# Kernel tuning notes

Measured on AMD Instinct MI355X. Metric: run time of the kernel, lower is better.

## Reference

```python
"""Hybrid bidirectional encoder block with two parallel token mixers merged by learned gates.

Before the first layer, 16 learned meta tokens are prepended to every sequence.
Each layer runs two sub-layers:
  1. Mixer. RMSNorm, then ONE combined input projection whose columns are split
     between a bidirectional multi-scale retention branch (RetNet, chunkwise
     recurrent form, one scan per direction) and a multi-head latent attention
     branch (DeepSeek-V3 MLA with low-rank q / kv compression and a decoupled
     shared rotary key). Each branch is projected to D_MODEL, the branches are
     merged by per-channel sigmoid gates computed from the same normalised
     input, and ONE output projection follows. Residual add.
  2. Channel mixer. RMSNorm, dense SwiGLU FFN, residual add.
A final RMSNorm is applied and the meta positions are dropped.

Inputs:  x (BATCH, SEQ, D_MODEL) float32, plus parameters (per-layer ones stacked
         with a leading DEPTH axis).
Output:  (BATCH, SEQ, D_MODEL).
"""
import jax, jax.numpy as jnp
from jax import lax
import numpy as np

D_MODEL = 1024
BATCH = 4
SEQ = 8192
DEPTH = 1

N_META = 16
CHUNK = 128
META_PAD = (-N_META) % CHUNK
RET_HEADS = 8
RET_DK = 64
RET_DV = 128
RET_QK_W = RET_HEADS * RET_DK
RET_V_W = RET_HEADS * RET_DV
MLA_HEADS = 8
MLA_Q_RANK = 384
MLA_KV_RANK = 256
MLA_NOPE = 64
MLA_ROPE = 32
MLA_DV = 64
MLA_QK = MLA_NOPE + MLA_ROPE
D_FF = ((-(-8 * D_MODEL // 3) + 255) // 256) * 256
ROPE_BASE = 10000.0
RMS_EPS = 1e-6
GN_EPS = 1e-5

SPLIT_SIZES = (RET_QK_W, RET_QK_W, RET_V_W, RET_V_W, MLA_Q_RANK, MLA_KV_RANK, MLA_ROPE, D_MODEL, D_MODEL)
SPLIT_IDX = tuple(int(s) for s in np.cumsum(SPLIT_SIZES)[:-1])
D_IN = int(sum(SPLIT_SIZES))


def _rmsnorm(x, w):
    xf = x.astype(jnp.float32)
    y = xf * lax.rsqrt(jnp.mean(xf * xf, axis=-1, keepdims=True) + RMS_EPS)
    return (y * w.astype(jnp.float32)).astype(x.dtype)


def _rope_tables(pos, dim):
    half = dim // 2
    inv = ROPE_BASE ** (-jnp.arange(half, dtype=jnp.float32) / half)
    ang = pos.astype(jnp.float32)[:, None] * inv[None, :]
    return jnp.cos(ang), jnp.sin(ang)


def _apply_rope(x, cos, sin):
    half = x.shape[-1] // 2
    xf = x.astype(jnp.float32)
    x1, x2 = xf[..., :half], xf[..., half:]
    return jnp.concatenate([x1 * cos - x2 * sin, x1 * sin + x2 * cos], axis=-1).astype(x.dtype)


def _retention_dir(q, k, v, log_gamma, inclusive):
    """Left-to-right chunkwise retention. q, k: (B, Lp, H, dk); v: (B, Lp, H, dv).
    o_i = sum_{j<=i (or j<i)} gamma^(i-j) (q_i . k_j) v_j, Lp a multiple of CHUNK."""
    B, Lp, H, dk = q.shape
    dv = v.shape[-1]
    n = Lp // CHUNK
    qc = q.reshape(B, n, CHUNK, H, dk)
    kc = k.reshape(B, n, CHUNK, H, dk)
    vc = v.reshape(B, n, CHUNK, H, dv)
    lg = log_gamma.astype(jnp.float32)
    idx = jnp.arange(CHUNK, dtype=jnp.float32)
    rel = idx[:, None] - idx[None, :]
    mask = rel >= 0 if inclusive else rel > 0
    dmask = jnp.exp(jnp.where(mask[None], lg[:, None, None] * rel[None], -jnp.inf)).astype(q.dtype)
    scores = jnp.einsum('bnihd,bnjhd->bnhij', qc, kc) * dmask
    inner = jnp.einsum('bnhij,bnjhe->bnihe', scores, vc)
    w_k = jnp.exp(lg[None, :] * (CHUNK - 1 - idx)[:, None]).astype(q.dtype)
    incr = jnp.einsum('bnjhd,jh,bnjhe->nbhde', kc, w_k, vc)
    g_chunk = jnp.exp(lg * CHUNK).astype(incr.dtype)[None, :, None, None]

    def step(state, u):
        return g_chunk * state + u, state

    state0 = jnp.zeros((B, H, dk, dv), incr.dtype)
    _, states_prev = lax.scan(step, state0, incr)
    w_q = jnp.exp(lg[None, :] * (idx + 1.0)[:, None]).astype(q.dtype)
    cross = jnp.einsum('bnihd,ih,nbhde->bnihe', qc, w_q, states_prev)
    return (inner + cross).reshape(B, Lp, H, dv)


def _bidir_retention(q, k, v, decay_f, decay_b):
    """Forward scan (j <= i, decay gamma_f) + backward scan (j > i, decay gamma_b)."""
    lg_f = -jnp.exp(decay_f.astype(jnp.float32))
    lg_b = -jnp.exp(decay_b.astype(jnp.float32))
    pad = ((0, 0), (META_PAD, 0), (0, 0), (0, 0))
    qp, kp, vp = jnp.pad(q, pad), jnp.pad(k, pad), jnp.pad(v, pad)
    fwd = _retention_dir(qp, kp, vp, lg_f, True)
    bwd = jnp.flip(_retention_dir(jnp.flip(qp, 1), jnp.flip(kp, 1), jnp.flip(vp, 1), lg_b, False), 1)
    return (fwd + bwd)[:, META_PAD:]


def _head_group_norm(y, w):
    B, L, H, dv = y.shape
    yf = y.astype(jnp.float32)
    mu = jnp.mean(yf, axis=-1, keepdims=True)
    var = jnp.mean(jnp.square(yf - mu), axis=-1, keepdims=True)
    yn = ((yf - mu) * lax.rsqrt(var + GN_EPS)).reshape(B, L, H * dv)
    return (yn * w.astype(jnp.float32)).astype(y.dtype)


def _mla_attention(q_nope, q_rope, k_nope, k_rope, v):
    """Bidirectional softmax attention over all keys, swept in CHUNK-query blocks.
    q_nope (B,L,H,64), q_rope (B,L,H,32), k_nope (B,L,H,64), k_rope (B,L,32) shared, v (B,L,H,64)."""
    B, L, H, _ = q_nope.shape
    Lp = L + META_PAD
    nb = Lp // CHUNK
    scale = MLA_QK ** -0.5

    def to_blocks(t):
        t = jnp.pad(t, ((0, 0), (META_PAD, 0), (0, 0), (0, 0)))
        return t.reshape(B, nb, CHUNK, H, t.shape[-1]).swapaxes(0, 1)

    def attend(qb):
        qn, qr = qb
        s = jnp.einsum('bqhd,bkhd->bhqk', qn, k_nope) + jnp.einsum('bqhr,bkr->bhqk', qr, k_rope)
        p = jax.nn.softmax(s.astype(jnp.float32) * scale, axis=-1).astype(v.dtype)
        return jnp.einsum('bhqk,bkhd->bqhd', p, v)

    out = lax.map(attend, (to_blocks(q_nope), to_blocks(q_rope)))
    return out.swapaxes(0, 1).reshape(B, Lp, H, MLA_DV)[:, META_PAD:]


def _mixer(u, w_in, decay_f, decay_b, gn_w, w_ret_out, q_norm_w, w_uq, kv_norm_w, w_uk, w_uv,
           w_mla_out, w_o, ret_cos, ret_sin, mla_cos, mla_sin):
    B, L, _ = u.shape
    proj = u @ w_in
    rq, rk, rv, rg, a_cq, a_ckv, a_kr, a_gret, a_gmla = jnp.split(proj, SPLIT_IDX, axis=-1)

    rq = _apply_rope(rq.reshape(B, L, RET_HEADS, RET_DK), ret_cos[:, None, :], ret_sin[:, None, :])
    rk = _apply_rope(rk.reshape(B, L, RET_HEADS, RET_DK), ret_cos[:, None, :], ret_sin[:, None, :]) * (RET_DK ** -0.5)
    rv = rv.reshape(B, L, RET_HEADS, RET_DV)
    y_ret = _head_group_norm(_bidir_retention(rq, rk, rv, decay_f, decay_b), gn_w)
    y_ret = (jax.nn.silu(rg) * y_ret) @ w_ret_out

    c_q = _rmsnorm(a_cq, q_norm_w)
    q = (c_q @ w_uq).reshape(B, L, MLA_HEADS, MLA_QK)
    q_nope = q[..., :MLA_NOPE]
    q_rope = _apply_rope(q[..., MLA_NOPE:], mla_cos[:, None, :], mla_sin[:, None, :])
    c_kv = _rmsnorm(a_ckv, kv_norm_w)
    k_nope = (c_kv @ w_uk).reshape(B, L, MLA_HEADS, MLA_NOPE)
    v = (c_kv @ w_uv).reshape(B, L, MLA_HEADS, MLA_DV)
    k_rope = _apply_rope(a_kr, mla_cos, mla_sin)
    y_mla = _mla_attention(q_nope, q_rope, k_nope, k_rope, v).reshape(B, L, MLA_HEADS * MLA_DV) @ w_mla_out

    merged = jax.nn.sigmoid(a_gret) * y_ret + jax.nn.sigmoid(a_gmla) * y_mla
    return merged @ w_o


def _swiglu(u, w_gate, w_up, w_down):
    return (jax.nn.silu(u @ w_gate) * (u @ w_up)) @ w_down


def setup_inputs(seed: int = 0) -> dict:
    key = jax.random.key(seed)
    ks = jax.random.split(key, 24)
    f32 = jnp.float32

    def nrm(k, shape, fan_in):
        return jax.random.normal(k, shape, f32) * (fan_in ** -0.5)

    def gain(k, shape):
        return 1.0 + 0.02 * jax.random.normal(k, shape, f32)

    h_idx = jnp.arange(RET_HEADS, dtype=f32)
    gamma = 1.0 - 2.0 ** (-5.0 - h_idx)
    decay_base = jnp.log(-jnp.log(gamma))
    return {
        'x': jax.random.normal(ks[0], (BATCH, SEQ, D_MODEL), f32),
        'meta_tokens': jax.random.normal(ks[1], (N_META, D_MODEL), f32),
        'norm_mix_w': gain(ks[2], (DEPTH, D_MODEL)),
        'w_in': nrm(ks[3], (DEPTH, D_MODEL, D_IN), D_MODEL),
        'ret_decay_fwd': decay_base[None] + 0.05 * jax.random.normal(ks[4], (DEPTH, RET_HEADS), f32),
        'ret_decay_bwd': decay_base[None] + 0.05 * jax.random.normal(ks[5], (DEPTH, RET_HEADS), f32),
        'ret_gn_w': gain(ks[6], (DEPTH, RET_V_W)),
        'w_ret_out': nrm(ks[7], (DEPTH, RET_V_W, D_MODEL), RET_V_W),
        'mla_q_norm_w': gain(ks[8], (DEPTH, MLA_Q_RANK)),
        'w_uq': nrm(ks[9], (DEPTH, MLA_Q_RANK, MLA_HEADS * MLA_QK), MLA_Q_RANK),
        'mla_kv_norm_w': gain(ks[10], (DEPTH, MLA_KV_RANK)),
        'w_uk': nrm(ks[11], (DEPTH, MLA_KV_RANK, MLA_HEADS * MLA_NOPE), MLA_KV_RANK),
        'w_uv': nrm(ks[12], (DEPTH, MLA_KV_RANK, MLA_HEADS * MLA_DV), MLA_KV_RANK),
        'w_mla_out': nrm(ks[13], (DEPTH, MLA_HEADS * MLA_DV, D_MODEL), MLA_HEADS * MLA_DV),
        'w_o': nrm(ks[14], (DEPTH, D_MODEL, D_MODEL), D_MODEL),
        'norm_ffn_w': gain(ks[15], (DEPTH, D_MODEL)),
        'w_ffn_gate': nrm(ks[16], (DEPTH, D_MODEL, D_FF), D_MODEL),
        'w_ffn_up': nrm(ks[17], (DEPTH, D_MODEL, D_FF), D_MODEL),
        'w_ffn_down': nrm(ks[18], (DEPTH, D_FF, D_MODEL), D_FF),
        'norm_final_w': gain(ks[19], (D_MODEL,)),
    }


def reference(x, meta_tokens, norm_mix_w, w_in, ret_decay_fwd, ret_decay_bwd, ret_gn_w, w_ret_out,
              mla_q_norm_w, w_uq, mla_kv_norm_w, w_uk, w_uv, w_mla_out, w_o, norm_ffn_w,
              w_ffn_gate, w_ffn_up, w_ffn_down, norm_final_w):
    B, S, D = x.shape
    L = S + N_META
    meta = jnp.broadcast_to(meta_tokens.astype(x.dtype)[None], (B, N_META, D))
    h = jnp.concatenate([meta, x], axis=1)
    pos = jnp.arange(L)
    ret_cos, ret_sin = _rope_tables(pos, RET_DK)
    mla_cos, mla_sin = _rope_tables(pos, MLA_ROPE)
    for l in range(DEPTH):
        h = h + _mixer(_rmsnorm(h, norm_mix_w[l]), w_in[l], ret_decay_fwd[l], ret_decay_bwd[l], ret_gn_w[l],
                       w_ret_out[l], mla_q_norm_w[l], w_uq[l], mla_kv_norm_w[l], w_uk[l], w_uv[l],
                       w_mla_out[l], w_o[l], ret_cos, ret_sin, mla_cos, mla_sin)
        h = h + _swiglu(_rmsnorm(h, norm_ffn_w[l]), w_ffn_gate[l], w_ffn_up[l], w_ffn_down[l])
    h = _rmsnorm(h, norm_final_w)
    return h[:, N_META:]
```

## Files before the change

### kernel.hip

```cpp
#include <hip/hip_runtime.h>
#include <hip/hip_cooperative_groups.h>
#include <stdint.h>
#include <cstdio>
namespace cg = cooperative_groups;

#ifndef MULTI_LAUNCH
#define MULTI_LAUNCH 0
#endif

typedef unsigned short u16;
typedef __attribute__((ext_vector_type(8))) short bf16x8;
typedef __attribute__((ext_vector_type(16))) float f32x16;
typedef __attribute__((ext_vector_type(4))) unsigned u32x4;
typedef __attribute__((ext_vector_type(2))) unsigned u32x2;
typedef __attribute__((ext_vector_type(2))) float f32x2;
typedef __attribute__((ext_vector_type(2))) __bf16 bf16x2v;

#define DI __device__ __forceinline__
#define MFMA32(a, b, c) __builtin_amdgcn_mfma_f32_32x32x16_bf16((a), (b), (c), 0, 0, 0)

constexpr int M = 32768;
constexpr int MT = 33024;
constexpr int NTHR = 512;
constexpr int SEQ = 8192;
// ... 903 lines not shown
#pragma unroll
    for (int eb = 0; eb < 4; ++eb)
#pragma unroll
      for (int g4 = 0; g4 < 4; ++g4) {
        u32x2* gp = (u32x2*)(grow + eb * 32 + 8 * g4 + 4 * hh);
        const u32x2 gv = *gp;
        const float y0 = (O[eb][4 * g4] - mu) * rstd * bflo(gv[0]);
        const float y1 = (O[eb][4 * g4 + 1] - mu) * rstd * bfhi(gv[0]);
        const float y2 = (O[eb][4 * g4 + 2] - mu) * rstd * bflo(gv[1]);
        const float y3 = (O[eb][4 * g4 + 3] - mu) * rstd * bfhi(gv[1]);
        u32x2 o = {pack2(y0, y1), pack2(y2, y3)};
        *gp = o;
        __builtin_amdgcn_sched_barrier(0);
      }
  }
}

DI void phase_mla_proj(const Params& p, char* smem) {
  char* ws = p.ws;
  const u16* KR = (const u16*)(ws + OFF_KR);
  u16* Q = (u16*)(ws + OFF_Q);
  u16* Kb = (u16*)(ws + OFF_K);
  u16* VT = (u16*)(ws + OFF_VT);
  u16* KM = (u16*)(ws + OFF_KM);
  u16* VM = (u16*)(ws + OFF_VM);
  const float2* TM = (const float2*)(ws + OFF_TMLA);
  const int tid = otid(), lane = tid & 63, wave = tid >> 6;
  const int wm = wave >> 1, wn = wave & 1, r = lane & 31, hh = lane >> 5;
  float* sRS = (float*)(smem + 133120);
  const float QSCALE = 0.10206207261596577f * 1.4426950408889634f;
  bool staged = false;
  for (int t = vbid(); t < 128 * 6; t += gridDim.x) {
    int mt, nt;
    tile_map(t, 128, 6, mt, nt);
    const int m0 = mt * 256, n0 = nt * 128;
    const u16 *nA = nullptr, *nB = nullptr;
    if (t + (int)gridDim.x < 128 * 6) {
      int mt2, nt2;
      tile_map(t + gridDim.x, 128, 6, mt2, nt2);
      nA = (const u16*)(ws + OFF_CQ) + (size_t)mt2 * 256 * 384; nB = (const u16*)(ws + OFF_WUQ) + (size_t)nt2 * 128 * 384;
    }
    RAW_BARRIER();
    if (tid < 256) {
      const float* ss = (const float*)(ws + OFF_SSQ) + (size_t)(m0 + tid) * 4;
      sRS[tid] = rsqrtf((ss[0] + ss[1] + ss[2]) * (1.f / 384.f) + 1e-6f) * QSCALE;
    }
    f32x16 acc[2][2];
#pragma unroll
    for (int mi = 0; mi < 2; ++mi)
#pragma unroll
      for (int ni = 0; ni < 2; ++ni) zero_acc(acc[mi][ni]);
    gemm_core<2>((const u16*)(ws + OFF_CQ) + (size_t)m0 * 384, 384, (const u16*)(ws + OFF_WUQ) + (size_t)n0 * 384, 384, 384, acc, smem, staged, nA, 384, nB, 384);
    staged = nA != nullptr;
    const int col0 = n0 + wn * 64;
    const int rl0 = wm * 64;
    if (col0 < 512) {
      u16* qbase = Q + (size_t)(m0 + rl0 + 4 * hh) * 768 + (col0 >> 6) * 96 + r;
#pragma unroll
      for (int mi = 0; mi < 2; ++mi)
#pragma unroll
        for (int i = 0; i < 16; ++i) {
          const int rlc = mi * 32 + (i & 3) + 8 * (i >> 2);
          const float rs = sRS[rl0 + 4 * hh + rlc];
          qbase[rlc * 768] = f2bf(acc[mi][0][i] * rs);
          qbase[rlc * 768 + 32] = f2bf(acc[mi][1][i] * rs);
        }
    } else {
      const int g = (col0 - 512) >> 6;
      const int head = 2 * g + (r >> 4), j = r & 15;
      u16* qbase = Q + (size_t)(m0 + rl0 + 4 * hh) * 768 + head * 96 + 64 + j;
#pragma unroll
      for (int mi = 0; mi < 2; ++mi)
#pragma unroll
        for (int i = 0; i < 16; ++i) {
          const int rlc = mi * 32 + (i & 3) + 8 * (i >> 2);
          const int rl = rl0 + 4 * hh + rlc;
          const float rs = sRS[rl];
          const float2 cs = TM[row_pos(m0 + rl) * 16 + j];
          const float x1 = acc[mi][0][i] * rs, x2 = acc[mi][1][i] * rs;
          qbase[rlc * 768] = f2bf(x1 * cs.x - x2 * cs.y);
          qbase[rlc * 768 + 16] = f2bf(x1 * cs.y + x2 * cs.x);
        }
    }
  }
  staged = false;
  for (int t = vbid(); t < 128 * 8; t += gridDim.x) {
    int mt, nt;
    tile_map(t, 128, 8, mt, nt);
    const int m0 = mt * 256, n0 = nt * 128;
    const u16 *nA = nullptr, *nB = nullptr;
    if (t + (int)gridDim.x < 128 * 8) {
      int mt2, nt2;
      tile_map(t + gridDim.x, 128, 8, mt2, nt2);
      nA = (const u16*)(ws + OFF_CKV) + (size_t)mt2 * 256 * 256; nB = (const u16*)(ws + OFF_WUKV) + (size_t)nt2 * 128 * 256;
    }
    RAW_BARRIER();
    if (tid < 256) {
      const float* ss = (const float*)(ws + OFF_SSKV) + (size_t)(m0 + tid) * 4;
      sRS[tid] = rsqrtf((ss[0] + ss[1]) * (1.f / 256.f) + 1e-6f);
    }
    f32x16 acc[2][2];
#pragma unroll
    for (int mi = 0; mi < 2; ++mi)
#pragma unroll
      for (int ni = 0; ni < 2; ++ni) zero_acc(acc[mi][ni]);
    gemm_core<2>((const u16*)(ws + OFF_CKV) + (size_t)m0 * 256, 256, (const u16*)(ws + OFF_WUKV) + (size_t)n0 * 256, 256, 256, acc, smem, staged, nA, 256, nB, 256);
    staged = nA != nullptr;
    const int col0 = n0 + wn * 64;
    const int rl0 = wm * 64;
    const int bb = m0 >> 13, key0 = m0 & (SEQ - 1);
    if (col0 < 512) {
      u16* kbase = Kb + ((size_t)(bb * 8 + (col0 >> 6)) * SEQ + key0 + rl0 + 4 * hh) * 96 + r;
#pragma unroll
      for (int mi = 0; mi < 2; ++mi)
#pragma unroll
        for (int i = 0; i < 16; ++i) {
          const int rlc = mi * 32 + (i & 3) + 8 * (i >> 2);
          const float rs = sRS[rl0 + 4 * hh + rlc];
          kbase[rlc * 96] = f2bf(acc[mi][0][i] * rs);
          kbase[rlc * 96 + 32] = f2bf(acc[mi][1][i] * rs);
        }
    } else {
      u16* vhead = VT + (size_t)(bb * 8 + ((col0 - 512) >> 6)) * 64 * SEQ;
#pragma unroll
      for (int mi = 0; mi < 2; ++mi) {
        const int rlm = rl0 + mi * 32;
        const float4 rsa = *(const float4*)(sRS + rlm + 4 * hh), rsb = *(const float4*)(sRS + rlm + 8 + 4 * hh);
        const float4 rsc = *(const float4*)(sRS + rlm + 16 + 4 * hh), rsd = *(const float4*)(sRS + rlm + 24 + 4 * hh);
        const float rsv[16] = {rsa.x, rsa.y, rsa.z, rsa.w, rsb.x, rsb.y, rsb.z, rsb.w, rsc.x, rsc.y, rsc.z, rsc.w, rsd.x, rsd.y, rsd.z, rsd.w};
#pragma unroll
        for (int ni = 0; ni < 2; ++ni) {
          float v[16];
#pragma unroll
          for (int i = 0; i < 16; ++i) v[i] = acc[mi][ni][i] * rsv[i];
          store_tokblk(vhead + ((size_t)((key0 + rlm) >> 3) * 64 + ni * 32 + r) * 8, 64, v, hh);
        }
      }
    }
  }
  {
    const int gtid = blockIdx.x * NTHR + tid, gthreads = gridDim.x * NTHR;
    const u16* CKV = (const u16*)(ws + OFF_CKV);
    const u16* WUKV = (const u16*)(ws + OFF_WUKV);
    const float* SSKV = (const float*)(ws + OFF_SSKV);
    for (int idx = gtid; idx < 64 * 1024; idx += gthreads) {
      const int row = idx >> 10, n = idx & 1023;
      float v = 0.f;
      if (row < 16) {
        const u32x4* a = (const u32x4*)(CKV + (size_t)(M + row) * 256);
        const u32x4* w = (const u32x4*)(WUKV + (size_t)n * 256);
        float acc = 0.f;
        for (int k = 0; k < 32; ++k) {
          const u32x4 av = a[k], wv = w[k];
#pragma unroll
          for (int j = 0; j < 4; ++j) acc += bflo(av[j]) * bflo(wv[j]) + bfhi(av[j]) * bfhi(wv[j]);
        }
        const float* ss = SSKV + (size_t)(M + row) * 4;
        v = acc * rsqrtf((ss[0] + ss[1]) * (1.f / 256.f) + 1e-6f);
      }
      if (n < 512) KM[(size_t)((n >> 6) * 64 + row) * 96 + (n & 63)] = f2bf(v);
      else VM[(size_t)((n - 512) >> 6) * 64 * 64 + ((size_t)(row >> 3) * 64 + ((n - 512) & 63)) * 8 + (row & 7)] = f2bf(v);
    }
  }
  {
    const int gtid = blockIdx.x * NTHR + tid, gthreads = gridDim.x * NTHR;
    const int total = (M + 64) * 8 * 4;
    for (int idx = gtid; idx < total; idx += gthreads) {
      const int c = idx & 3, head = (idx >> 2) & 7, row = idx >> 5;
      const u32x4 v = *(const u32x4*)(KR + (size_t)row * 32 + c * 8);
      if (row < M) {
        const int bb = row >> 13, key = row & (SEQ - 1);
        *(u32x4*)(Kb + ((size_t)(bb * 8 + head) * SEQ + key) * 96 + 64 + c * 8) = v;
      } else {
        *(u32x4*)(KM + (size_t)(head * 64 + (row - M)) * 96 + 64 + c * 8) = v;
      }
    }
  }
}

DI void phase_attn(const Params& p, char* smem) {
  char* ws = p.ws;
  const u16* Q = (const u16*)(ws + OFF_Q);
  const u16* Kb = (const u16*)(ws + OFF_K);
  const u16* VT = (const u16*)(ws + OFF_VT);
  const u16* KM = (const u16*)(ws + OFF_KM);
  const u16* VM = (const u16*)(ws + OFF_VM);
  u16* AO = (u16*)(ws + OFF_AO);
  char* sK0 = smem;
  char* sK1 = smem + 12288;
  char* sV0 = smem + 24576;
  char* sV1 = smem + 32768;
  const int tid = otid(), lane = tid & 63, wave = tid >> 6;
  const int r = lane & 31, hh = lane >> 5;
  const int r_sw = (r & 0x13) | ((r & 4) << 1) | ((r & 8) >> 1);
  const int kw0 = (tid / 12) * 192 + (((tid % 12) ^ (((tid / 12) >> 2) & 3)) << 4);
  const int ci1 = tid + 512;
  const int kw1 = (ci1 / 12) * 192 + (((ci1 % 12) ^ (((ci1 / 12) >> 2) & 3)) << 4);
  const int vw = (tid & 63) * 128 + (((tid >> 6) ^ (((tid & 63) >> 1) & 7)) << 4);
  const bool k2 = tid < 256;
  const int grp = __builtin_amdgcn_readfirstlane(wave) >> 2;
  const int kr0 = r_sw * 192, kr1 = (32 + r_sw) * 192, ksw = (r_sw >> 2) & 3;
  const int vr0 = r * 128, vr1 = (32 + r) * 128, vsw = (r >> 1) & 7;
  const u32x4 ones_u = {0x3F803F80u, 0x3F803F80u, 0x3F803F80u, 0x3F803F80u};
  const bf16x8 ones = __builtin_bit_cast(bf16x8, ones_u);
  for (int item = vbid(); item < 32 * 32; item += gridDim.x) {
    const int qb = item & 31, bh = item >> 5;
    const int b = bh >> 3, h = bh & 7;
    const int qrow = b * SEQ + qb * 256 + wave * 32 + r;
    bf16x8 qf[6];
#pragma unroll
    for (int s = 0; s < 6; ++s) qf[s] = *(const bf16x8*)(Q + (size_t)qrow * 768 + h * 96 + (2 * s + hh) * 8);
    const u16* Kg = Kb + (size_t)bh * SEQ * 96;
    const u16* Vg = VT + (size_t)bh * 64 * SEQ;
    const u16* Kmeta = KM + (size_t)h * 64 * 96;
    const u16* Vmeta = VM + (size_t)h * 64 * 64;
    f32x16 O[2], negm;
    zero_acc(O[0]); zero_acc(O[1]); zero_acc(negm);
    float mrun = 0.f, lrun = 0.f;
    u32x4 rk0, rk1, rv;
#define A_LOADK(T, RK0, RK1)                                                        \
  if ((T) <= 128) {                                                                 \
    const u16* ks_ = (T) == 128 ? Kmeta : Kg + (size_t)(T) * 64 * 96;               \
    RK0 = *(const u32x4*)(ks_ + (size_t)tid * 8);                                   \
    if (k2) RK1 = *(const u32x4*)(ks_ + (size_t)(tid + 512) * 8);                   \
  }
#define A_LOADV(T, RV)                                                              \
  if ((T) <= 128) {                                                                 \
    const u16* vs_ = (T) == 128 ? Vmeta : Vg + (size_t)(T) * 4096;                  \
    RV = *(const u32x4*)(vs_ + (size_t)tid * 8);                                    \
  }
#define A_WRITEK(DST, RK0, RK1) { *(u32x4*)((DST) + kw0) = RK0; if (k2) *(u32x4*)((DST) + kw1) = RK1; }
#define A_WRITEV(DST, RV) { *(u32x4*)((DST) + vw) = RV; }
#define A_QK(S, KB, MREF)                                                           \
  {                                                                                 \
    MREF = mrun;                                                                    \
    _Pragma("unroll") for (int s = 0; s < 6; ++s) {                                 \
      const int co_ = (((2 * s + hh) ^ ksw) << 4);                                  \
      const bf16x8 a0_ = *(const bf16x8*)((KB) + kr0 + co_);                        \
      const bf16x8 a1_ = *(const bf16x8*)((KB) + kr1 + co_);                        \
      if (s == 0) {                                                                 \
        S[0] = MFMA32(a0_, qf[s], negm);                                            \
        S[1] = MFMA32(a1_, qf[s], negm);                                            \
      } else {                                                                      \
        S[0] = MFMA32(a0_, qf[s], S[0]);                                            \
        S[1] = MFMA32(a1_, qf[s], S[1]);                                            \
      }                                                                             \
    }                                                                               \
  }
#define A_SOFTMAX_PV(S, VB, MASKED, MREF, FIRST)                                    \
  {                                                                                 \
    if (MASKED) {                                                                   \
      _Pragma("unroll") for (int i = 0; i < 16; ++i) { if (i >= 8) S[0][i] = -INFINITY; S[1][i] = -INFINITY; }  \
    }                                                                               \
    float mx_ = S[0][0];                                                            \
    _Pragma("unroll") for (int i = 1; i < 16; ++i) mx_ = fmaxf(mx_, S[0][i]);       \
    _Pragma("unroll") for (int i = 0; i < 16; ++i) mx_ = fmaxf(mx_, S[1][i]);       \
    mx_ = fmaxf(mx_, __shfl_xor(mx_, 32));                                          \
    const float d_ = MREF - mrun;                                                   \
    const float cand_ = mx_ + d_;                                                   \
    const bool upd_ = (FIRST) || cand_ > 8.f;                                       \
    if (__builtin_amdgcn_ballot_w64(upd_ || d_ != 0.f) != 0) {                      \
      const float mnew_ = upd_ ? mrun + cand_ : mrun;                               \
      const float shift_ = MREF - mnew_;                                            \
      const float alpha_ = (FIRST) ? 1.f : __builtin_amdgcn_exp2f(mrun - mnew_);    \
      mrun = mnew_;                                                                 \
      _Pragma("unroll") for (int i = 0; i < 16; ++i) {                              \
        O[0][i] *= alpha_; O[1][i] *= alpha_;                                       \
        S[0][i] += shift_; S[1][i] += shift_;                                       \
      }                                                                             \
      lrun *= alpha_;                                                               \
      _Pragma("unroll") for (int i = 0; i < 16; ++i) negm[i] = -mnew_;              \
    }                                                                               \
    _Pragma("unroll") for (int sp = 0; sp < 4; ++sp) {                              \
      const int mb = sp >> 1, t_ = sp & 1;                                          \
      u32x4 pf_;                                                                    \
      float e_[8];                                                                  \
      _Pragma("unroll") for (int q = 0; q < 8; ++q) { e_[q] = __builtin_amdgcn_exp2f(S[mb][8 * t_ + q]); lrun += e_[q]; }  \
      pf_[0] = pack2(e_[0], e_[1]); pf_[1] = pack2(e_[2], e_[3]);                   \
      pf_[2] = pack2(e_[4], e_[5]); pf_[3] = pack2(e_[6], e_[7]);                   \
      const int co_ = (((2 * sp + hh) ^ vsw) << 4);                                 \
      const bf16x8 v0_ = *(const bf16x8*)((VB) + vr0 + co_);                        \
      const bf16x8 v1_ = *(const bf16x8*)((VB) + vr1 + co_);                        \
      const bf16x8 pb_ = __builtin_bit_cast(bf16x8, pf_);                           \
      O[0] = MFMA32(v0_, pb_, O[0]);                                                \
      O[1] = MFMA32(v1_, pb_, O[1]);                                                \
    }                                                                               \
  }
#define A_STEP(J, SCUR, MCUR, SNEXT, MNEXT, KW, VW, KR, VR, RK0, RK1, RV)           \
  {                                                                                 \
    A_WRITEK(KW, RK0, RK1)                                                          \
    A_LOADK((J) + 3, RK0, RK1)                                                      \
    __builtin_amdgcn_sched_barrier(0);                                              \
    __builtin_amdgcn_s_setprio(1);                                                  \
    A_QK(SNEXT, KR, MNEXT)                                                          \
    __builtin_amdgcn_s_setprio(0);                                                  \
    RAW_BARRIER();                                                                  \
    A_WRITEV(VW, RV)                                                                \
    A_LOADV((J) + 2, RV)                                                            \
    __builtin_amdgcn_sched_barrier(0);                                              \
    A_SOFTMAX_PV(SCUR, VR, false, MCUR, (J) == 0)                                   \
    RAW_BARRIER();                                                                  \
  }
    __syncthreads();
    {
      u32x4 tk0, tk1;
      A_LOADK(0, rk0, rk1) A_LOADV(0, rv) A_LOADK(1, tk0, tk1)
      A_WRITEK(sK0, rk0, rk1) A_WRITEV(sV0, rv)
      A_LOADK(2, rk0, rk1) A_LOADV(1, rv)
      A_WRITEK(sK1, tk0, tk1)
    }
    __syncthreads();
    f32x16 SA[2], SB[2];
    float mrefA, mrefB;
    A_QK(SA, sK0, mrefA)
    RAW_BARRIER();
    if (grp == 1) __builtin_amdgcn_s_barrier();
    for (int j = 0; j < 128; j += 2) {
      A_STEP(j, SA, mrefA, SB, mrefB, sK0, sV1, sK1, sV0, rk0, rk1, rv)
      A_STEP(j + 1, SB, mrefB, SA, mrefA, sK1, sV0, sK0, sV1, rk0, rk1, rv)
    }
    RAW_BARRIER();
    A_SOFTMAX_PV(SA, sV0, true, mrefA, false)
    if (grp == 0) RAW_BARRIER();
#undef A_LOADK
#undef A_LOADV
#undef A_WRITEK
#undef A_WRITEV
#undef A_QK
#undef A_SOFTMAX_PV
#undef A_STEP
    lrun += __shfl_xor(lrun, 32);
    const float inv = 1.f / lrun;
    u16* dst = AO + (size_t)qrow * 512 + h * 64;
#pragma unroll
    for (int dvb = 0; dvb < 2; ++dvb)
#pragma unroll
      for (int g4 = 0; g4 < 4; ++g4) {
        u32x2 o = {pack2(O[dvb][4 * g4] * inv, O[dvb][4 * g4 + 1] * inv), pack2(O[dvb][4 * g4 + 2] * inv, O[dvb][4 * g4 + 3] * inv)};
        *(u32x2*)(dst + dvb * 32 + 8 * g4 + 4 * hh) = o;
      }
  }
}

DI void phase_merge(const Params& p, char* smem) {
  char* ws = p.ws;
  const u16* YR = (const u16*)(ws + OFF_RG);
  const u16* AO = (const u16*)(ws + OFF_AO);
  const u16* GRET = (const u16*)(ws + OFF_GRET);
  const u16* GMLA = (const u16*)(ws + OFF_GMLA);
  const u16* WRET = (const u16*)(ws + OFF_WRET);
  const u16* WMLA = (const u16*)(ws + OFF_WMLA);
  u16* MG = (u16*)(ws + OFF_MG);
  const int tid = otid(), lane = tid & 63, wave = tid >> 6;
  const int wm = wave >> 1, wn = wave & 1, r = lane & 31, hh = lane >> 5;
  bool staged = false;
  for (int t = vbid(); t < 128 * 8; t += gridDim.x) {
    int mt, nt;
    tile_map(t, 128, 8, mt, nt);
    const int m0 = mt * 256, n0 = nt * 128;
    const u16 *nA = nullptr, *nB = nullptr;
    if (t + (int)gridDim.x < 128 * 8) {
      int mt2, nt2;
      tile_map(t + gridDim.x, 128, 8, mt2, nt2);
      nA = YR + (size_t)mt2 * 256 * 1024; nB = WRET + (size_t)nt2 * 128 * 1024;
    }
    f32x16 a1[2][2], a2[2][2];
#pragma unroll
    for (int mi = 0; mi < 2; ++mi)
#pragma unroll
      for (int ni = 0; ni < 2; ++ni) { zero_acc(a1[mi][ni]); zero_acc(a2[mi][ni]); }
    gemm_core<2>(YR + (size_t)m0 * 1024, 1024, WRET + (size_t)n0 * 1024, 1024, 1024, a1, smem, staged,
                 AO + (size_t)m0 * 512, 512, WMLA + (size_t)n0 * 512, 512);
    gemm_core<2>(AO + (size_t)m0 * 512, 512, WMLA + (size_t)n0 * 512, 512, 512, a2, smem, true, nA, 1024, nB, 1024);
    staged = nA != nullptr;
    {
      const int R = (m0 + wm * 64) >> 6, C0 = (n0 + wn * 64) >> 5;
#pragma unroll
      for (int mi = 0; mi < 2; ++mi) {
#pragma unroll
        for (int ni = 0; ni < 2; ++ni) {
          const size_t go = ((((size_t)R * 32 + C0 + ni) * 2 + mi) * 64 + lane) * 16;
          const u32x4 g0 = *(const u32x4*)(GRET + go), g1 = *(const u32x4*)(GRET + go + 8);
          const u32x4 h0 = *(const u32x4*)(GMLA + go), h1 = *(const u32x4*)(GMLA + go + 8);
          u16* mrow = MG + (size_t)(m0 + wm * 64 + mi * 32 + 4 * hh) * 1024 + n0 + wn * 64 + ni * 32 + r;
#pragma unroll
          for (int i = 0; i < 16; ++i) {
            const unsigned gu = i < 8 ? g0[i >> 1] : g1[(i - 8) >> 1];
            const unsigned hu = i < 8 ? h0[i >> 1] : h1[(i - 8) >> 1];
            const float gr = (i & 1) ? bfhi(gu) : bflo(gu);
            const float gm = (i & 1) ? bfhi(hu) : bflo(hu);
            mrow[(size_t)((i & 3) + 8 * (i >> 2)) * 1024] = f2bf(gr * a1[mi][ni][i] + gm * a2[mi][ni][i]);
          }
        }
        __builtin_amdgcn_sched_barrier(0);
      }
    }
  }
}

DI void phase_wo(const Params& p, char* smem) {
  char* ws = p.ws;
  const u16* MG = (const u16*)(ws + OFF_MG);
  const u16* WO = (const u16*)(ws + OFF_WO);
  u16* H1B = (u16*)(ws + OFF_H1B);
  float* SS1 = (float*)(ws + OFF_SS1);
  const int tid = otid(), lane = tid & 63, wave = tid >> 6;
  const int wm = wave >> 1, wn = wave & 1, r = lane & 31, hh = lane >> 5;
  bool staged = false;
  for (int t = vbid(); t < 128 * 4; t += gridDim.x) {
    int mt, nt;
    tile_map(t, 128, 4, mt, nt);
    const int m0 = mt * 256, n0 = nt * 256;
    const u16 *nA = nullptr, *nB = nullptr;
    if (t + (int)gridDim.x < 128 * 4) {
      int mt2, nt2;
      tile_map(t + gridDim.x, 128, 4, mt2, nt2);
      nA = MG + (size_t)mt2 * 256 * 1024; nB = WO + (size_t)nt2 * 256 * 1024;
    }
    f32x16 acc[2][4];
#pragma unroll
    for (int mi = 0; mi < 2; ++mi)
#pragma unroll
      for (int ni = 0; ni < 4; ++ni) zero_acc(acc[mi][ni]);
    gemm8<false>(MG + (size_t)m0 * 1024, 1024, WO + (size_t)n0 * 1024, 1024, 1024, acc, smem);
    const int col0 = n0 + wn * 128;
#pragma unroll
    for (int mi = 0; mi < 2; ++mi) {
#pragma unroll
      for (int i = 0; i < 16; ++i) {
        const int row = m0 + wm * 64 + mi * 32 + crow(i, hh);
#pragma unroll
        for (int ni = 0; ni < 4; ++ni) {
          const size_t o = (size_t)row * 1024 + col0 + ni * 32 + r;
          const float v = p.x[o] + acc[mi][ni][i];
          acc[mi][ni][i] = v;
          H1B[o] = f2bf(v);
        }
      }
      __builtin_amdgcn_sched_barrier(0);
    }
    rowss_partial<4>(acc, smem, SS1, 8, col0 >> 7, m0, true);
  }
}

DI void phase_gu(const Params& p, char* smem) {
  char* ws = p.ws;
  const u16* H1B = (const u16*)(ws + OFF_H1B);
  const u16* WGU = (const u16*)(ws + OFF_WGU);
  const float* SS1 = (const float*)(ws + OFF_SS1);
  u16* ACT = (u16*)(ws + OFF_ACT);
  float* sRS = (float*)(smem + 133120);
  const int tid = otid(), lane = tid & 63, wave = tid >> 6;
  const int wm = wave >> 1, wn = wave & 1, r = lane & 31, hh = lane >> 5;
  constexpr int NT = 5632 / 256;
  bool staged = false;
  for (int t = vbid(); t < 128 * NT; t += gridDim.x) {
    int mt, nt;
    tile_map(t, 128, NT, mt, nt);
    const int m0 = mt * 256, n0 = nt * 256;
    const u16 *nA = nullptr, *nB = nullptr;
    if (t + (int)gridDim.x < 128 * NT) {
      int mt2, nt2;
      tile_map(t + gridDim.x, 128, NT, mt2, nt2);
      nA = H1B + (size_t)mt2 * 256 * 1024; nB = WGU + (size_t)nt2 * 256 * 1024;
    }
    RAW_BARRIER();
    if (tid < 256) {
      const float4 a = *(const float4*)(SS1 + (size_t)(m0 + tid) * 8), b = *(const float4*)(SS1 + (size_t)(m0 + tid) * 8 + 4);
      sRS[tid] = rsqrtf((a.x + a.y + a.z + a.w + b.x + b.y + b.z + b.w) * (1.f / 1024.f) + 1e-6f);
    }
    f32x16 acc[2][4];
#pragma unroll
    for (int mi = 0; mi < 2; ++mi)
#pragma unroll
      for (int ni = 0; ni < 4; ++ni) zero_acc(acc[mi][ni]);
    gemm8<true>(H1B + (size_t)m0 * 1024, 1024, WGU + (size_t)n0 * 1024, 1024, 1024, acc, smem);
    const int col0 = n0 + wn * 128;
#pragma unroll
    for (int mi = 0; mi < 2; ++mi) {
      const int rl = wm * 64 + mi * 32 + r;
      const float rs = sRS[rl];
      u16* arow = ACT + (size_t)(m0 + rl) * DFF + (col0 >> 1);
#pragma unroll
      for (int gi = 0; gi < 2; ++gi) {
        float v[16];
#pragma unroll
        for (int i = 0; i < 16; ++i) v[i] = siluf_(acc[mi][2 * gi][i] * rs) * (acc[mi][2 * gi + 1][i] * rs);
        store_block32(arow + gi * 32, v, hh);
      }
    }
  }
}

DI void phase_down(const Params& p, char* smem) {
  char* ws = p.ws;
  const u16* ACT = (const u16*)(ws + OFF_ACT);
  const u16* WD = (const u16*)(ws + OFF_WD);
  const u16* H1B = (const u16*)(ws + OFF_H1B);
  const int tid = otid(), lane = tid & 63, wave = tid >> 6;
  const int wm = wave >> 1, wn = wave & 1, r = lane & 31, hh = lane >> 5;
  bool staged = false;
  for (int t = vbid(); t < 128 * 4; t += gridDim.x) {
    int mt, nt;
    tile_map(t, 128, 4, mt, nt);
    const int m0 = mt * 256, n0 = nt * 256;
    const u16 *nA = nullptr, *nB = nullptr;
    if (t + (int)gridDim.x < 128 * 4) {
      int mt2, nt2;
      tile_map(t + gridDim.x, 128, 4, mt2, nt2);
      nA = ACT + (size_t)mt2 * 256 * DFF; nB = WD + (size_t)nt2 * 256 * DFF;
    }
    f32x16 acc[2][4];
#pragma unroll
    for (int mi = 0; mi < 2; ++mi)
#pragma unroll
      for (int ni = 0; ni < 4; ++ni) zero_acc(acc[mi][ni]);
    gemm8<false>(ACT + (size_t)m0 * DFF, DFF, WD + (size_t)n0 * DFF, DFF, DFF, acc, smem);
    const int col0 = n0 + wn * 128;
#pragma unroll
    for (int mi = 0; mi < 2; ++mi) {
#pragma unroll
      for (int i = 0; i < 16; ++i) {
        const int row = m0 + wm * 64 + mi * 32 + crow(i, hh);
#pragma unroll
        for (int ni = 0; ni < 4; ++ni) {
          const size_t o = (size_t)row * 1024 + col0 + ni * 32 + r;
          p.out[o] = bf2f(H1B[o]) + acc[mi][ni][i];
        }
      }
      __builtin_amdgcn_sched_barrier(0);
    }
  }
}

DI void phase_final(const Params& p) {
  const int gtid = blockIdx.x * NTHR + threadIdx.x, gthreads = gridDim.x * NTHR;
  const int lane = threadIdx.x & 63;
  const int gwave = gtid >> 6, nwaves = gthreads >> 6;
  float4 w[4];
#pragma unroll
  for (int q = 0; q < 4; ++q) w[q] = *(const float4*)(p.norm_final_w + q * 256 + lane * 4);
  for (int row0 = gwave * 4; row0 < M; row0 += nwaves * 4) {
    float4 v[4][4];
#pragma unroll
    for (int k = 0; k < 4; ++k)
#pragma unroll
      for (int q = 0; q < 4; ++q) v[k][q] = *(const float4*)(p.out + (size_t)(row0 + k) * 1024 + q * 256 + lane * 4);
#pragma unroll
    for (int k = 0; k < 4; ++k) {
      float ss = 0.f;
#pragma unroll
      for (int q = 0; q < 4; ++q) ss += v[k][q].x * v[k][q].x + v[k][q].y * v[k][q].y + v[k][q].z * v[k][q].z + v[k][q].w * v[k][q].w;
      ss = wave_sum(ss);
      const float rs = rsqrtf(ss * (1.f / 1024.f) + 1e-6f);
#pragma unroll
      for (int q = 0; q < 4; ++q) {
        float4 o = make_float4(v[k][q].x * rs * w[q].x, v[k][q].y * rs * w[q].y, v[k][q].z * rs * w[q].z, v[k][q].w * rs * w[q].w);
        *(float4*)(p.out + (size_t)(row0 + k) * 1024 + q * 256 + lane * 4) = o;
      }
    }
  }
}

#define XB_TMO      128
#define XB_XCNT(j)  (256  + 64 * (j))
#define XB_XSUB(j)  (1280 + 64 * (j))
#define XB_XGEN(j)  (2304 + 64 * (j))
#define XB_TOP      3328
#define XB_TOPGEN   3392
#define XCD_BAR_WORDS 3456
#define XB_SPIN_CAP (1u << 18)
#define LAS __attribute__((address_space(3)))

DI unsigned xb_ld(unsigned* p)              { return __hip_atomic_load(p, __ATOMIC_RELAXED, __HIP_MEMORY_SCOPE_AGENT); }
DI unsigned xb_add(unsigned* p, unsigned v) { return __hip_atomic_fetch_add(p, v, __ATOMIC_RELAXED, __HIP_MEMORY_SCOPE_AGENT); }
DI unsigned xb_xcc_id() { return (unsigned)__builtin_amdgcn_s_getreg((3 << 11) | 20) & 0xFu; }
#define XB_SPIN(cond, bar) do { unsigned _sp = 0; while (cond) { __builtin_amdgcn_s_sleep(1); \
    if ((++_sp & 255u) == 0u) { if (xb_ld(&(bar)[XB_TMO])) break; if (_sp > XB_SPIN_CAP) { atomicAdd(&(bar)[XB_TMO], 1u); break; } } } } while (0)

struct XcdBarrier {
    unsigned* bar; unsigned x;
    volatile LAS unsigned* st;
};

DI XcdBarrier xcd_barrier_post(unsigned* bar, volatile LAS unsigned* st) {
    XcdBarrier b; b.bar = bar; b.x = xb_xcc_id(); b.st = st;
    if (threadIdx.x == 0) (void)xb_add(&bar[XB_XCNT(b.x)], 1u);
    return b;
}
DI void xcd_barrier_complete(unsigned* bar, unsigned x, unsigned& nloc, unsigned& nx) {
    const unsigned G = gridDim.x * gridDim.y * gridDim.z;
    unsigned sum, cnt, mine, sp = 0u;
    for (;;) {
        sum = 0u; cnt = 0u; mine = 0u;
#pragma unroll
        for (unsigned j = 0; j < 16; ++j) { const unsigned c = xb_ld(&bar[XB_XCNT(j)]); sum += c; cnt += (c > 0u) ? 1u : 0u; mine = (j == x) ? c : mine; }
        if (sum == G) break;
        __builtin_amdgcn_s_sleep(1);
        if ((++sp & 255u) == 0u) { if (xb_ld(&bar[XB_TMO])) break; if (sp > XB_SPIN_CAP) { atomicAdd(&bar[XB_TMO], 1u); break; } }
    }
    nloc = mine > 0u ? mine : 1u; nx = cnt > 0u ? cnt : 1u;
}

DI void xcd_barrier(const XcdBarrier& b) {
    asm volatile("s_waitcnt vmcnt(0)" ::: "memory");
    __syncthreads();
    if (threadIdx.x == 0) {
        unsigned* bar = b.bar;
        __builtin_amdgcn_s_waitcnt(0);
        unsigned nloc = b.st[0], nx = b.st[1];
        if (nloc == 0u) { xcd_barrier_complete(bar, b.x, nloc, nx); b.st[0] = nloc; b.st[1] = nx; }
        const unsigned old = xb_add(&bar[XB_XSUB(b.x)], 1u);
        const unsigned gen = old / nloc;
        if (old + 1u == (gen + 1u) * nloc) {
            __builtin_amdgcn_fence(__ATOMIC_RELEASE, "agent");
            asm volatile("s_waitcnt vmcnt(0)" ::: "memory");
            const unsigned og = xb_add(&bar[XB_TOP], 1u);
            const unsigned tg = og / nx;
            if (og + 1u == (tg + 1u) * nx) xb_add(&bar[XB_TOPGEN], 1u);
            else XB_SPIN(xb_ld(&bar[XB_TOPGEN]) == tg, bar);
            __builtin_amdgcn_fence(__ATOMIC_ACQUIRE, "agent");
            xb_add(&bar[XB_XGEN(b.x)], 1u);
            asm volatile("s_waitcnt vmcnt(0)" ::: "memory");
        } else {
            XB_SPIN(xb_ld(&bar[XB_XGEN(b.x)]) == gen, bar);
            __builtin_amdgcn_fence(__ATOMIC_ACQUIRE, "agent");
            asm volatile("s_waitcnt vmcnt(0)" ::: "memory");
        }
    }
    __syncthreads();
}

DI void grid_barrier(unsigned* ctr, unsigned target) {
  asm volatile("s_waitcnt vmcnt(0)" ::: "memory");
  __syncthreads();
  if (threadIdx.x == 0) {
    __builtin_amdgcn_fence(__ATOMIC_RELEASE, "agent");
    asm volatile("s_waitcnt vmcnt(0)" ::: "memory");
    __hip_atomic_fetch_add(ctr, 1u, __ATOMIC_RELAXED, __HIP_MEMORY_SCOPE_AGENT);
    while (__hip_atomic_load(ctr, __ATOMIC_RELAXED, __HIP_MEMORY_SCOPE_AGENT) < target) __builtin_amdgcn_s_sleep(2);
    __builtin_amdgcn_fence(__ATOMIC_ACQUIRE, "agent");
    asm volatile("s_waitcnt vmcnt(0)" ::: "memory");
  }
  __syncthreads();
}

constexpr int NPHASE = 12;

#if MULTI_LAUNCH
#define PH_ARGS , int ph_lo, int ph_hi
#define RUN_PHASE(k, call) if (ph_lo <= (k) && (k) < ph_hi) { call; }
#else
#define PH_ARGS
#define RUN_PHASE(k, call) { call; if ((k) + 1 < NPHASE) { XcdBarrier b_; b_.bar = (unsigned*)(p.ws + OFF_BAR); b_.x = xb_xcc_id(); b_.st = (volatile LAS unsigned*)&xb_words; xcd_barrier(b_); } }
#endif

__global__ void __launch_bounds__(512, 2) mega(Params p PH_ARGS) {
  __shared__ __attribute__((aligned(16))) char smem[134144];
  __shared__ uint4 xb_words;
  if (threadIdx.x == 0) xb_words = make_uint4(0u, 0u, 0u, 0u);
  __syncthreads();
  if (p.ws == nullptr) cg::this_grid().sync();
  (void)xcd_barrier_post((unsigned*)(p.ws + OFF_BAR), (volatile LAS unsigned*)&xb_words);
  RUN_PHASE(0, phase_prep(p, smem))
  RUN_PHASE(1, phase_proj(p, smem))
  RUN_PHASE(2, phase_ret_incr(p, smem))
  RUN_PHASE(3, phase_ret_scan(p))
  RUN_PHASE(4, phase_ret_out(p, smem))
  RUN_PHASE(5, phase_mla_proj(p, smem))
  RUN_PHASE(6, phase_attn(p, smem))
  RUN_PHASE(7, phase_merge(p, smem))
  RUN_PHASE(8, phase_wo(p, smem))
  RUN_PHASE(9, phase_gu(p, smem))
  RUN_PHASE(10, phase_down(p, smem))
  RUN_PHASE(11, phase_final(p))
}

extern "C" void kernel_launch(void* const* d_in, const int* in_sizes, int n_in, void* d_out, int out_size,
                              void* d_ws, size_t ws_size, hipStream_t stream) {
  static int grid_blocks = 0;
  if (!grid_blocks) {
    int dev = 0, cus = 0, per_cu = 0;
    hipGetDevice(&dev);
    hipDeviceGetAttribute(&cus, hipDeviceAttributeMultiprocessorCount, dev);
    hipOccupancyMaxActiveBlocksPerMultiprocessor(&per_cu, mega, NTHR, 0);
    if (per_cu > 1) per_cu = 1;
    if (per_cu < 1) per_cu = 1;
    grid_blocks = cus * per_cu;
  }
  Params p{};
  p.x = (const float*)d_in[0]; p.meta = (const float*)d_in[1]; p.norm_mix_w = (const float*)d_in[2];
  p.w_in = (const float*)d_in[3]; p.decay_f = (const float*)d_in[4]; p.decay_b = (const float*)d_in[5];
  p.gn_w = (const float*)d_in[6]; p.w_ret_out = (const float*)d_in[7]; p.q_norm_w = (const float*)d_in[8];
  p.w_uq = (const float*)d_in[9]; p.kv_norm_w = (const float*)d_in[10]; p.w_uk = (const float*)d_in[11];
  p.w_uv = (const float*)d_in[12]; p.w_mla_out = (const float*)d_in[13]; p.w_o = (const float*)d_in[14];
  p.norm_ffn_w = (const float*)d_in[15]; p.w_gate = (const float*)d_in[16]; p.w_up = (const float*)d_in[17];
  p.w_down = (const float*)d_in[18]; p.norm_final_w = (const float*)d_in[19];
  p.out = (float*)d_out;
// ... 12 lines not shown
```

Measured before the change: 2.426 ms.

## Merge gated branch GEMMs into one 256-wide accumulator via gate-ratio rescale

The merge phase now uses 256x256 tiles and a single accumulator set. It computes the retention GEMM, rescales by g_ret/g_mla, accumulates the MLA GEMM into the same registers, then multiplies by g_mla on store. This halves accumulator registers per output and doubles the N tile, improving operand reuse, but drops the cross-tile prefetch staging. It also adds a reciprocal and a clamp on the gate, which changes numerics slightly. The attention prologue K/V load order is also simplified to reuse one register set.

```diff
diff --git a/kernel.hip b/kernel.hip
--- a/kernel.hip
+++ b/kernel.hip
@@ -1229,13 +1229,11 @@
     RAW_BARRIER();                                                                  \
   }
     __syncthreads();
-    {
-      u32x4 tk0, tk1;
-      A_LOADK(0, rk0, rk1) A_LOADV(0, rv) A_LOADK(1, tk0, tk1)
-      A_WRITEK(sK0, rk0, rk1) A_WRITEV(sV0, rv)
-      A_LOADK(2, rk0, rk1) A_LOADV(1, rv)
-      A_WRITEK(sK1, tk0, tk1)
-    }
+    A_LOADK(0, rk0, rk1) A_LOADV(0, rv)
+    A_WRITEK(sK0, rk0, rk1) A_WRITEV(sV0, rv)
+    A_LOADK(1, rk0, rk1)
+    A_WRITEK(sK1, rk0, rk1)
+    A_LOADK(2, rk0, rk1) A_LOADV(1, rv)
     __syncthreads();
     f32x16 SA[2], SB[2];
     float mrefA, mrefB;
@@ -1278,49 +1276,67 @@
   const u16* WRET = (const u16*)(ws + OFF_WRET);
   const u16* WMLA = (const u16*)(ws + OFF_WMLA);
   u16* MG = (u16*)(ws + OFF_MG);
-  const int tid = otid(), lane = tid & 63, wave = tid >> 6;
-  const int wm = wave >> 1, wn = wave & 1, r = lane & 31, hh = lane >> 5;
-  bool staged = false;
-  for (int t = vbid(); t < 128 * 8; t += gridDim.x) {
+  for (int t = vbid(); t < 128 * 4; t += gridDim.x) {
     int mt, nt;
-    tile_map(t, 128, 8, mt, nt);
-    const int m0 = mt * 256, n0 = nt * 128;
-    const u16 *nA = nullptr, *nB = nullptr;
-    if (t + (int)gridDim.x < 128 * 8) {
-      int mt2, nt2;
-      tile_map(t + gridDim.x, 128, 8, mt2, nt2);
-      nA = YR + (size_t)mt2 * 256 * 1024; nB = WRET + (size_t)nt2 * 128 * 1024;
-    }
-    f32x16 a1[2][2], a2[2][2];
+    tile_map(t, 128, 4, mt, nt);
+    const int m0 = mt * 256, n0 = nt * 256;
+    f32x16 acc[2][4];
 #pragma unroll
     for (int mi = 0; mi < 2; ++mi)
 #pragma unroll
-      for (int ni = 0; ni < 2; ++ni) { zero_acc(a1[mi][ni]); zero_acc(a2[mi][ni]); }
-    gemm_core<2>(YR + (size_t)m0 * 1024, 1024, WRET + (size_t)n0 * 1024, 1024, 1024, a1, smem, staged,
-                 AO + (size_t)m0 * 512, 512, WMLA + (size_t)n0 * 512, 512);
-    gemm_core<2>(AO + (size_t)m0 * 512, 512, WMLA + (size_t)n0 * 512, 512, 512, a2, smem, true, nA, 1024, nB, 1024);
-    staged = nA != nullptr;
+      for (int ni = 0; ni < 4; ++ni) zero_acc(acc[mi][ni]);
+    gemm8<false>(YR + (size_t)m0 * 1024, 1024, WRET + (size_t)n0 * 1024, 1024, 1024, acc, smem);
+    __builtin_amdgcn_sched_barrier(0);
     {
-      const int R = (m0 + wm * 64) >> 6, C0 = (n0 + wn * 64) >> 5;
-#pragma unroll
-      for (int mi = 0; mi < 2; ++mi) {
-#pragma unroll
-        for (int ni = 0; ni < 2; ++ni) {
-          const size_t go = ((((size_t)R * 32 + C0 + ni) * 2 + mi) * 64 + lane) * 16;
-          const u32x4 g0 = *(const u32x4*)(GRET + go), g1 = *(const u32x4*)(GRET + go + 8);
-          const u32x4 h0 = *(const u32x4*)(GMLA + go), h1 = *(const u32x4*)(GMLA + go + 8);
-          u16* mrow = MG + (size_t)(m0 + wm * 64 + mi * 32 + 4 * hh) * 1024 + n0 + wn * 64 + ni * 32 + r;
-#pragma unroll
-          for (int i = 0; i < 16; ++i) {
-            const unsigned gu = i < 8 ? g0[i >> 1] : g1[(i - 8) >> 1];
-            const unsigned hu = i < 8 ? h0[i >> 1] : h1[(i - 8) >> 1];
-            const float gr = (i & 1) ? bfhi(gu) : bflo(gu);
-            const float gm = (i & 1) ? bfhi(hu) : bflo(hu);
-            mrow[(size_t)((i & 3) + 8 * (i >> 2)) * 1024] = f2bf(gr * a1[mi][ni][i] + gm * a2[mi][ni][i]);
+      const int tid = otid(), lane = tid & 63, wave = tid >> 6;
+      const size_t gbase = ((size_t)((m0 + (wave >> 1) * 64) >> 6) * 32 + ((n0 + (wave & 1) * 128) >> 5)) * 2;
+#pragma unroll
+      for (int mi = 0; mi < 2; ++mi)
+#pragma unroll
+        for (int np = 0; np < 2; ++np) {
+#pragma unroll
+          for (int nq = 0; nq < 2; ++nq) {
+            const int ni = 2 * np + nq;
+            const size_t go = ((gbase + (size_t)ni * 2 + mi) * 64 + lane) * 16;
+            const u32x4 g0 = *(const u32x4*)(GRET + go), g1 = *(const u32x4*)(GRET + go + 8);
+            const u32x4 h0 = *(const u32x4*)(GMLA + go), h1 = *(const u32x4*)(GMLA + go + 8);
+#pragma unroll
+            for (int i = 0; i < 16; ++i) {
+              const unsigned gu = i < 8 ? g0[i >> 1] : g1[(i - 8) >> 1];
+              const unsigned hu = i < 8 ? h0[i >> 1] : h1[(i - 8) >> 1];
+              const float gr = (i & 1) ? bfhi(gu) : bflo(gu);
+              const float gm = fmaxf((i & 1) ? bfhi(hu) : bflo(hu), 1e-20f);
+              acc[mi][ni][i] *= gr * __builtin_amdgcn_rcpf(gm);
+            }
           }
-        }
-        __builtin_amdgcn_sched_barrier(0);
-      }
+          __builtin_amdgcn_sched_barrier(0);
+        }
+    }
+    gemm_core<4>(AO + (size_t)m0 * 512, 512, WMLA + (size_t)n0 * 512, 512, 512, acc, smem);
+    __builtin_amdgcn_sched_barrier(0);
+    {
+      const int tid = otid(), lane = tid & 63, wave = tid >> 6;
+      const int wm = wave >> 1, wn = wave & 1, r = lane & 31, hh = lane >> 5;
+      const size_t gbase = ((size_t)((m0 + wm * 64) >> 6) * 32 + ((n0 + wn * 128) >> 5)) * 2;
+#pragma unroll
+      for (int mi = 0; mi < 2; ++mi)
+#pragma unroll
+        for (int np = 0; np < 2; ++np) {
+#pragma unroll
+          for (int nq = 0; nq < 2; ++nq) {
+            const int ni = 2 * np + nq;
+            const size_t go = ((gbase + (size_t)ni * 2 + mi) * 64 + lane) * 16;
+            const u32x4 h0 = *(const u32x4*)(GMLA + go), h1 = *(const u32x4*)(GMLA + go + 8);
+            u16* mrow = MG + (size_t)(m0 + wm * 64 + mi * 32 + 4 * hh) * 1024 + n0 + wn * 128 + ni * 32 + r;
+#pragma unroll
+            for (int i = 0; i < 16; ++i) {
+              const unsigned hu = i < 8 ? h0[i >> 1] : h1[(i - 8) >> 1];
+              const float gm = fmaxf((i & 1) ? bfhi(hu) : bflo(hu), 1e-20f);
+              mrow[(size_t)((i & 3) + 8 * (i >> 2)) * 1024] = f2bf(gm * acc[mi][ni][i]);
+            }
+          }
+          __builtin_amdgcn_sched_barrier(0);
+        }
     }
   }
 }
```

Result: faster. 2.337 ms (-3.7%).
